# Performance work log

Measured on AMD Instinct MI355X. Metric: run time of the kernel, lower is better.

Reference implementation:

```python
"""Two-layer hybrid bidirectional encoder trunk (interleaved token mixers, DeepNorm post-LN, adaLN conditioning).

Layer i uses token mixer (i mod 2): 0 -> 2-D neighbourhood attention over the 64-wide token grid,
1 -> grouped Fourier token mixing (real part of the 2-D DFT per channel group) + linear map.
Every layer is followed by a gated ConvFFN (depthwise width-3 centred conv before the activation).
Each sub-layer: u = x*(1+scale)+shift ; x <- LayerNorm(alpha*x + (1+gate)*f(u)), with shift/scale/gate
produced from the per-sequence conditioning vector c.

Inputs:  x (BATCH, SEQ, D_MODEL) float32, c (BATCH, D_MODEL) float32, plus parameters.
Output:  (BATCH, SEQ, D_MODEL).
"""
import jax, jax.numpy as jnp
from jax import lax
import numpy as np

D_MODEL = 1024
BATCH = 8
SEQ = 4096
DEPTH = 2

N_MIXERS = 2
GRID_W = 64
NA_HEADS = 16
NA_HEAD_DIM = D_MODEL // NA_HEADS
NA_WIN_ROWS = 8
NA_WIN_COLS = 16
FN_GROUPS = 8
FN_GROUP_DIM = D_MODEL // FN_GROUPS
D_FF = ((8 * D_MODEL // 3 + 127) // 128) * 128
CONV_W = 3
LN_EPS = 1e-5
ALPHA = (2.0 * DEPTH) ** 0.25
BETA = (8.0 * DEPTH) ** -0.25
N_NA_LAYERS = (DEPTH + 1) // 2
N_FN_LAYERS = DEPTH // 2


def layer_norm(x, g, b):
    xf = x.astype(jnp.float32)
    mu = jnp.mean(xf, axis=-1, keepdims=True)
    var = jnp.mean(jnp.square(xf - mu), axis=-1, keepdims=True)
    y = (xf - mu) * lax.rsqrt(var + LN_EPS)
    return (y * g.astype(jnp.float32) + b.astype(jnp.float32)).astype(x.dtype)


def neighborhood_attention(u, w_qkv, rpb, w_o):
    B, S, D = u.shape
    rows = S // GRID_W
    kr = min(NA_WIN_ROWS, rows)
    qkv = jnp.einsum('bsd,de->bse', u, w_qkv)
    q, k, v = jnp.split(qkv, 3, axis=-1)
    grid = lambda t: t.reshape(B, rows, GRID_W, NA_HEADS, NA_HEAD_DIM)
    q = grid(q) * (NA_HEAD_DIM ** -0.5)
    k = grid(k)
    v = grid(v)
    qcol = np.arange(GRID_W)
    col_start = np.clip(qcol - NA_WIN_COLS // 2, 0, GRID_W - NA_WIN_COLS)
    kcol = np.arange(GRID_W)
    col_in = (kcol[None, :] >= col_start[:, None]) & (kcol[None, :] < col_start[:, None] + NA_WIN_COLS)
    dc_idx = np.clip(kcol[None, :] - qcol[:, None] + NA_WIN_COLS - 1, 0, 2 * NA_WIN_COLS - 2)
    row_start = np.clip(np.arange(rows) - kr // 2, 0, rows - kr)
    col_mask = jnp.asarray(col_in)[None, None, :, None, :]

    def one_row(args):
        r, rs = args
        q_r = lax.dynamic_index_in_dim(q, r, axis=1, keepdims=False)
        k_b = lax.dynamic_slice_in_dim(k, rs, kr, axis=1)
        v_b = lax.dynamic_slice_in_dim(v, rs, kr, axis=1)
        s = jnp.einsum('bqhd,bikhd->bhqik', q_r, k_b, preferred_element_type=jnp.float32)
        dr_idx = rs + jnp.arange(kr) - r + NA_WIN_ROWS - 1
        bias = rpb[:, dr_idx[None, :, None], dc_idx[:, None, :]]
        s = s + bias[None].astype(jnp.float32)
        s = jnp.where(col_mask, s, -jnp.inf)
        p = jax.nn.softmax(s.reshape(B, NA_HEADS, GRID_W, kr * GRID_W), axis=-1)
        p = p.reshape(B, NA_HEADS, GRID_W, kr, GRID_W).astype(v_b.dtype)
        return jnp.einsum('bhqik,bikhd->bqhd', p, v_b)

    out = lax.map(one_row, (jnp.arange(rows, dtype=jnp.int32), jnp.asarray(row_start, dtype=jnp.int32)))
    out = jnp.transpose(out, (1, 0, 2, 3, 4)).reshape(B, S, D)
    return jnp.einsum('bsd,de->bse', out, w_o)


def fourier_mix(u, w_o):
    B, S, D = u.shape
    ug = u.astype(jnp.float32).reshape(B, S, FN_GROUPS, FN_GROUP_DIM)
    y = jnp.fft.fftn(ug, axes=(1, 3), norm='ortho').real
    y = y.reshape(B, S, D).astype(u.dtype)
    return jnp.einsum('bsd,de->bse', y, w_o)


def conv_ffn(u, w_up, conv_w, conv_b, w_down):
    S = u.shape[1]
    a, g = jnp.split(jnp.einsum('bsd,df->bsf', u, w_up), 2, axis=-1)
    half = CONV_W // 2
    ap = jnp.pad(a, ((0, 0), (half, half), (0, 0)))
    a = conv_b + sum(ap[:, j:j + S] * conv_w[j] for j in range(CONV_W))
    h = jax.nn.gelu(a) * g
    return jnp.einsum('bsf,fd->bsd', h, w_down)


def setup_inputs(seed: int = 0) -> dict:
    key = jax.random.key(seed)
    ks = jax.random.split(key, 20)
    D, F = D_MODEL, D_FF
    nrm = lambda k, shape, s: jax.random.normal(k, shape, jnp.float32) * s
    x = nrm(ks[0], (BATCH, SEQ, D), 1.0)
    c = nrm(ks[1], (BATCH, D), 1.0)
    ada_w = nrm(ks[2], (DEPTH, D, 6 * D), 0.1 * D ** -0.5)
    ada_b = nrm(ks[3], (DEPTH, 6 * D), 0.01)
    w_qk = nrm(ks[4], (N_NA_LAYERS, D, 2 * D), D ** -0.5)
    w_v = nrm(ks[5], (N_NA_LAYERS, D, D), BETA * D ** -0.5)
    na_w_qkv = jnp.concatenate([w_qk, w_v], axis=-1)
    na_rpb = nrm(ks[6], (N_NA_LAYERS, NA_HEADS, 2 * NA_WIN_ROWS - 1, 2 * NA_WIN_COLS - 1), 0.02)
    na_w_o = nrm(ks[7], (N_NA_LAYERS, D, D), BETA * D ** -0.5)
    fn_w_o = nrm(ks[8], (N_FN_LAYERS, D, D), BETA * D ** -0.5)
    ln1_g = 1.0 + nrm(ks[9], (DEPTH, D), 0.01)
    ln1_b = nrm(ks[10], (DEPTH, D), 0.01)
    ffn_w_up = nrm(ks[11], (DEPTH, D, 2 * F), BETA * D ** -0.5)
    ffn_conv_w = nrm(ks[12], (DEPTH, CONV_W, F), CONV_W ** -0.5)
    ffn_conv_b = nrm(ks[13], (DEPTH, F), 0.01)
    ffn_w_down = nrm(ks[14], (DEPTH, F, D), BETA * F ** -0.5)
    ln2_g = 1.0 + nrm(ks[15], (DEPTH, D), 0.01)
    ln2_b = nrm(ks[16], (DEPTH, D), 0.01)
    return {"x": x, "c": c, "ada_w": ada_w, "ada_b": ada_b,
            "na_w_qkv": na_w_qkv, "na_rpb": na_rpb, "na_w_o": na_w_o, "fn_w_o": fn_w_o,
            "ln1_g": ln1_g, "ln1_b": ln1_b,
            "ffn_w_up": ffn_w_up, "ffn_conv_w": ffn_conv_w, "ffn_conv_b": ffn_conv_b, "ffn_w_down": ffn_w_down,
            "ln2_g": ln2_g, "ln2_b": ln2_b}


def reference(x, c, ada_w, ada_b, na_w_qkv, na_rpb, na_w_o, fn_w_o, ln1_g, ln1_b,
              ffn_w_up, ffn_conv_w, ffn_conv_b, ffn_w_down, ln2_g, ln2_b):
    cs = jax.nn.silu(c)
    for i in range(DEPTH):
        mod = jnp.einsum('bd,de->be', cs, ada_w[i]) + ada_b[i]
        sh1, sc1, g1, sh2, sc2, g2 = jnp.split(mod[:, None, :], 6, axis=-1)
        u = x * (1.0 + sc1) + sh1
        j = i // N_MIXERS
        if i % N_MIXERS == 0:
            y = neighborhood_attention(u, na_w_qkv[j], na_rpb[j], na_w_o[j])
        else:
            y = fourier_mix(u, fn_w_o[j])
        x = layer_norm(ALPHA * x + (1.0 + g1) * y, ln1_g[i], ln1_b[i])
        u = x * (1.0 + sc2) + sh2
        y = conv_ffn(u, ffn_w_up[i], ffn_conv_w[i], ffn_conv_b[i], ffn_w_down[i])
        x = layer_norm(ALPHA * x + (1.0 + g2) * y, ln2_g[i], ln2_b[i])
    return x
```

## Files before the change

### kernel.hip

```cpp
#include <hip/hip_runtime.h>
#include <hip/hip_cooperative_groups.h>
#include <cstdio>
#include <cstdint>
namespace cg = cooperative_groups;

#ifndef MK_ONE_LAUNCH
#define MK_ONE_LAUNCH 1
#endif

namespace pg8 {
#define PG8_LAS __attribute__((address_space(3)))
typedef _Float16 h16;
typedef _Float16 h16x8 __attribute__((ext_vector_type(8)));
typedef _Float16 h16x2 __attribute__((ext_vector_type(2)));
typedef float f32x4 __attribute__((ext_vector_type(4)));
typedef float f32x2 __attribute__((ext_vector_type(2)));
typedef unsigned u32x4 __attribute__((ext_vector_type(4)));
typedef unsigned u32x2 __attribute__((ext_vector_type(2)));
constexpr int BM = 256, BK = 64, HALF = 128, HTB = HALF * BK * 2  , STAGE_BYTES = 8 * HTB, NXCD = 8, WGM = 8;

__host__ __device__ __forceinline__ int lds_byte(int r, int c) { const int st = (r >> 4) * 2 + (c >> 5), rr = r & 15, cc = c & 31, ob = rr * 64 + cc * 2; return st * 1024 + (ob ^ (((ob >> 9) & 1) << 5)); }
__host__ __device__ __forceinline__ void stage_rc(int b, int& R, int& C) { const int st = b / 1024, sb = b % 1024, swz = sb ^ (((sb >> 9) & 1) << 5); R = (st >> 1) * 16 + swz / 64; C = (st & 1) * 32 + (swz % 64) / 2; }
__host__ __device__ __forceinline__ int perm32(int rho) { const int n = rho >> 4, i = rho & 15; return 8 * (i >> 2) + 4 * n + (i & 3); }

// ... 204 lines not shown
            } else {
            PG8_LDB(B0, 0, 0); PG8_SCHED; PG8_LDA(At, 0, 0); PG8_STAGE(PG8_SA(1, 1), a1 + hstepA, voffA);
            PG8_WAIT_L(8); PG8_BAR; PG8_WAIT_L(0); PG8_MMA(0, 0, At, B0); PG8_BAR; PG8_SCHED;
            PG8_LDB(B1, 0, 1); PG8_STAGE(PG8_SB(0, 0), b2, voffB);
            PG8_BAR; PG8_WAIT_L(0); PG8_MMA(0, 1, At, B1); PG8_BAR;
            PG8_LDA(At, 0, 1); PG8_STAGE(PG8_SA(0, 0), a2, voffA);
            PG8_BAR; PG8_WAIT_L(0); PG8_MMA(1, 0, At, B0); PG8_BAR; PG8_SCHED;
            PG8_STAGE(PG8_SB(0, 1), b2 + hstepB, voffB);
            PG8_WAIT_V(6); PG8_BAR; PG8_MMA(1, 1, At, B1); PG8_BAR;
            PG8_LDB(B0, 1, 0); PG8_SCHED; PG8_LDA(At, 1, 0); PG8_STAGE(PG8_SA(0, 1), a2 + hstepA, voffA);
            PG8_WAIT_L(8); PG8_BAR; PG8_WAIT_L(0); PG8_MMA(0, 0, At, B0); PG8_BAR; PG8_SCHED;
            PG8_LDB(B1, 1, 1); PG8_STAGE(PG8_SB(1, 0), b3, voffB);
            PG8_BAR; PG8_WAIT_L(0); PG8_MMA(0, 1, At, B1); PG8_BAR;
            PG8_LDA(At, 1, 1); PG8_STAGE(PG8_SA(1, 0), a3, voffA);
            PG8_BAR; PG8_WAIT_L(0); PG8_MMA(1, 0, At, B0); PG8_BAR; PG8_SCHED;
            PG8_STAGE(PG8_SB(1, 1), b3 + hstepB, voffB);
            PG8_WAIT_V(6); PG8_BAR; PG8_MMA(1, 1, At, B1); PG8_BAR;
            }
        }
        if constexpr (ALIGN_EPI) { if (wr == 0) PG8_BAR; }
        if constexpr (!Epi::AFTER_DRAIN) { E(acc, cur, wr, wc, fr, fq); S.done(cur); }
        if (!has_next) break;
#pragma unroll
        for (int a = 0; a < 2; ++a)
#pragma unroll
            for (int b = 0; b < 2; ++b)
#pragma unroll
                for (int m = 0; m < 4; ++m)
#pragma unroll
                    for (int n = 0; n < 2; ++n) acc[a][b][m][n] = (f32x4){0.f, 0.f, 0.f, 0.f};
        cur = nxt; cA = nA; cB = nB; ++ui;
        if constexpr (ALIGN_EPI) { if (wr == 1) PG8_BAR; }
    }
    PG8_WAIT_V(0);
    if constexpr (!ALIGN_EPI) { if (wr == 0) PG8_BAR; }
    PG8_BAR;
    if constexpr (Epi::AFTER_DRAIN) { E.fused(acc, cur, wr, wc, fr, fq, lds, wid, lane); S.done(cur); }
#undef PG8_SA
#undef PG8_SB
#undef PG8_STAGE
#undef PG8_LDA
#undef PG8_LDB
#undef PG8_MMA
#undef PG8_WAIT_V
#undef PG8_WAIT_L
#undef PG8_BAR
#undef PG8_SCHED
}
}

using pg8::h16; using pg8::h16x8; using pg8::f32x4; using pg8::f32x2; using pg8::u32x4; using pg8::u32x2; using pg8::pk_h2;
#define LAS __attribute__((address_space(3)))
constexpr int NWAVES = 8;
constexpr int D = 1024, BATCH = 8, SEQ = 4096, M = BATCH * SEQ, FF = 2816, NH = 16, HD = 64;
constexpr float LN_EPS = 1e-5f;
constexpr size_t MiB = 1u << 20;
constexpr size_t WS_MOD = 0;
constexpr size_t WS_STATS = 1 * MiB;
constexpr size_t WS_DFT128 = 1 * MiB + 512 * 1024;
constexpr size_t WS_BAR = 1 * MiB + 768 * 1024;
constexpr size_t WS_WQK = 2 * MiB, WS_WV = 6 * MiB, WS_WO = 8 * MiB, WS_FWO = 10 * MiB, WS_WUP0 = 12 * MiB, WS_WUP1 = 23 * MiB, WS_WDN0 = 34 * MiB, WS_WDN1 = 34 * MiB + 5632 * 1024, WS_EDGE = 46 * MiB;
constexpr size_t WS_U = 80 * MiB, WS_ZA = 144 * MiB, WS_BIG = 272 * MiB, WS_END = 464 * MiB;
constexpr size_t WS_QK = WS_BIG, WS_VT = WS_BIG + 128 * MiB, WS_H = WS_BIG, WS_PQT = WS_BIG, WS_F = WS_BIG + 128 * MiB;
static_assert(WS_WDN1 + 5632 * 1024 <= WS_EDGE && WS_EDGE + (size_t)512 * 6 * 2816 * 4 <= WS_U, "ws map");
constexpr int LDS_BYTES = 152 * 1024;
constexpr int ATT_K_OFF = 0, ATT_V_OFF = 73728, ATT_VSTRIDE = 1160, ATT_B_OFF = ATT_V_OFF + 64 * ATT_VSTRIDE;
static_assert(ATT_B_OFF + 2048 <= LDS_BYTES, "lds map");
constexpr int N_PHASES = 18;
#define PROBE_MASK 0
#define PROBE_SYNC 0

struct Args { const float* in[16]; float* out; unsigned char* ws; int ph_lo, ph_hi, coop, pad; };

__device__ __forceinline__ float wave_sum(float v) {
#pragma unroll
    for (int o = 1; o < 64; o <<= 1) v += __shfl_xor(v, o);
    return v;
}
__device__ __forceinline__ int clipi(int v, int lo, int hi) { return v < lo ? lo : (v > hi ? hi : v); }

template <int KIND>
__device__ __forceinline__ void p0_transpose_item(const float* W, int ldw, int col0, int K, int ncols, h16* WT, LAS float* scr, int item, int lane) {
    const int nblk = ncols / 32, kb = item / nblk, nb = item % nblk, k0 = 64 * kb, n0 = 32 * nb;
#pragma unroll 8
    for (int i = 0; i < 32; ++i) { const int kk = 2 * i + (lane >> 5); scr[kk * 33 + (lane & 31)] = W[(size_t)(k0 + kk) * ldw + col0 + n0 + (lane & 31)]; }
    asm volatile("s_waitcnt lgkmcnt(0)" ::: "memory");
    const int c = lane & 7;
#pragma unroll
    for (int j = 0; j < 4; ++j) { const int n = (lane >> 3) + 8 * j; const LAS float* s = scr + (8 * c) * 33 + n;
        u32x4 o; o.x = pk_h2(s[0 * 33], s[1 * 33]); o.y = pk_h2(s[2 * 33], s[3 * 33]); o.z = pk_h2(s[4 * 33], s[5 * 33]); o.w = pk_h2(s[6 * 33], s[7 * 33]);
        int dr = n0 + n;
        if (KIND == 1) { const int f = dr % FF, isg = dr / FF; dr = (f >> 7) * 256 + isg * 128 + (f & 127); }
        *(u32x4*)(WT + (size_t)dr * K + k0 + 8 * c) = o; }
    asm volatile("s_waitcnt lgkmcnt(0)" ::: "memory");
}

template <int MODE, bool PERMROWS = false>
__device__ __forceinline__ void ln_rows(const float* src, const float* gam, const float* bet, const float* modsh, const float* modsc, h16* U, float* stats, float* outf, int G, int wid, int lane) {
    const int gw = blockIdx.x * NWAVES + wid, NGW = G * NWAVES;
    f32x4 gm[4], bt[4];
    if (MODE != 0) {
#pragma unroll
        for (int j = 0; j < 4; ++j) { gm[j] = *((const f32x4*)gam + lane + 64 * j); bt[j] = *((const f32x4*)bet + lane + 64 * j); }
    }
    for (int row = gw; row < M; row += NGW) {
        const int b = row >> 12;
        const f32x4* xr = (const f32x4*)(src + (size_t)row * D) + lane;
        f32x4 v[4];
#pragma unroll
        for (int j = 0; j < 4; ++j) v[j] = xr[64 * j];
        if (MODE != 0) {
            float s = 0.f;
#pragma unroll
            for (int j = 0; j < 4; ++j) s += (v[j].x + v[j].y) + (v[j].z + v[j].w);
            const float mean = wave_sum(s) * (1.f / D); float s2 = 0.f;
#pragma unroll
            for (int j = 0; j < 4; ++j) { v[j] = v[j] - mean; s2 += (v[j].x * v[j].x + v[j].y * v[j].y) + (v[j].z * v[j].z + v[j].w * v[j].w); }
            const float rstd = 1.f / sqrtf(wave_sum(s2) * (1.f / D) + LN_EPS);
            if (MODE == 1 && lane == 0) *(f32x2*)(stats + 2 * row) = (f32x2){mean, rstd};
#pragma unroll
            for (int j = 0; j < 4; ++j) v[j] = v[j] * rstd * gm[j] + bt[j];
        }
        if (MODE == 2) {
            f32x4* o = (f32x4*)(outf + (size_t)row * D) + lane;
#pragma unroll
            for (int j = 0; j < 4; ++j) o[64 * j] = v[j];
        } else {
            const f32x4* sh = (const f32x4*)(modsh + b * 6144) + lane; const f32x4* sc = (const f32x4*)(modsc + b * 6144) + lane;
            const int urow = PERMROWS ? ((row & ~4095) | ((row & 63) << 6) | ((row >> 6) & 63)) : row;
            u32x2* o8 = (u32x2*)(U + (size_t)urow * D) + lane;
#pragma unroll
            for (int j = 0; j < 4; ++j) { const f32x4 t = v[j] * (sc[64 * j] + 1.0f) + sh[64 * j]; u32x2 w; w.x = pk_h2(t.x, t.y); w.y = pk_h2(t.z, t.w); o8[64 * j] = w; }
        }
    }
}

__device__ __forceinline__ void ffn_fixup(const float* edge, const float* cw, const float* cb, h16* H, int G) {
    const int total = 512 * 2 * (FF / 4);
    int tid = threadIdx.x; asm volatile("" : "+v"(tid));
    for (int it = blockIdx.x * 512 + tid; it < total; it += G * 512) {
        const int f4 = it % (FF / 4), rest = it / (FF / 4), which = rest & 1, blk = rest >> 1, f = 4 * f4;
        const float* eb = edge + (size_t)blk * 6 * FF + f;
        f32x4 p, a, q, g; const f32x4 z4 = (f32x4){0.f, 0.f, 0.f, 0.f};
        if (which == 0) { p = ((blk & 63) == 0) ? z4 : *(const f32x4*)(eb - 6 * FF + 3 * FF); a = *(const f32x4*)(eb); q = *(const f32x4*)(eb + FF); g = *(const f32x4*)(eb + 4 * FF); }
        else { p = *(const f32x4*)(eb + 2 * FF); a = *(const f32x4*)(eb + 3 * FF); q = ((blk & 63) == 63) ? z4 : *(const f32x4*)(eb + 6 * FF); g = *(const f32x4*)(eb + 5 * FF); }
        const f32x4 w0 = *(const f32x4*)(cw + f), w1 = *(const f32x4*)(cw + FF + f), w2 = *(const f32x4*)(cw + 2 * FF + f), bb = *(const f32x4*)(cb + f);
        const f32x4 v = bb + w0 * p + w1 * a + w2 * q;
        const int row = blk * 64 + (which ? 63 : 0);
        u32x2 w; w.x = pk_h2(pg8::gelu_tanh(v.x) * g.x, pg8::gelu_tanh(v.y) * g.y); w.y = pk_h2(pg8::gelu_tanh(v.z) * g.z, pg8::gelu_tanh(v.w) * g.w);
        *(u32x2*)(H + (size_t)row * FF + f) = w;
    }
}

__device__ __forceinline__ void attn_phase(LAS unsigned char* lds, const h16* QK, const h16* VT, const float* rpb, h16* AO, int G, int tid, int wid, int lane) {
    LAS unsigned char* Kl = lds + ATT_K_OFF; LAS unsigned char* Vl = lds + ATT_V_OFF; LAS float* Bl = (LAS float*)(lds + ATT_B_OFF);
    const int l15 = lane & 15, fq = lane >> 4;
    for (int uid = blockIdx.x; uid < BATCH * NH * 32; uid += G) {
        const int rp = uid & 31, h = (uid >> 5) & 15, b = uid >> 9;
        const int r0 = 2 * rp, ulo = clipi(r0 - 4, 0, 56), uhi = clipi(r0 - 3, 0, 56) + 7, nrows = uhi - ulo + 1;
        {
            const h16* kg = QK + (size_t)(b * SEQ + ulo * 64) * 2048 + 1024 + h * 64;
            const h16* vg = VT + (size_t)(h * 64) * M + b * SEQ + ulo * 64;
            u32x4 kv[9];
#pragma unroll
            for (int it = 0; it < 9; ++it) { const int c = tid + 512 * it, tok = c >> 3, ch = c & 7;
                if (tok < nrows * 64) kv[it] = *(const u32x4*)(kg + (size_t)tok * 2048 + ch * 8); }
            if (tid < 465) Bl[tid] = rpb[h * 465 + tid];
#pragma unroll
            for (int it = 0; it < 9; ++it) { const int c = tid + 512 * it, tok = c >> 3, ch = c & 7;
                if (tok < nrows * 64) *(LAS u32x4*)(Kl + tok * 128 + ((ch ^ ((tok >> 1) & 7)) * 16)) = kv[it]; }
            asm volatile("" ::: "memory");
#pragma unroll
            for (int it = 0; it < 9; ++it) { const int c = tid + 512 * it, d = c / 72, ch = c % 72;
                if (ch < nrows * 8) kv[it] = *(const u32x4*)(vg + (size_t)d * M + ch * 8); }
#pragma unroll
            for (int it = 0; it < 9; ++it) { const int c = tid + 512 * it, d = c / 72, ch = c % 72;
                if (ch < nrows * 8) { LAS u32x2* p = (LAS u32x2*)(Vl + d * ATT_VSTRIDE + ch * 16); p[0] = (u32x2){kv[it].x, kv[it].y}; p[1] = (u32x2){kv[it].z, kv[it].w}; } }
        }
        __syncthreads();
        {
            const int qr = r0 + (wid >> 2), qcb = wid & 3, rs = clipi(qr - 4, 0, 56), srow0 = rs - ulo;
            const int cq = qcb * 16 + l15, cs = clipi(cq - 8, 0, 48);
            const h16* qp = QK + (size_t)(b * SEQ + qr * 64 + cq) * 2048 + h * 64 + fq * 8;
            const h16x8 q0 = *(const h16x8*)qp, q1 = *(const h16x8*)(qp + 32);
            float mx = -INFINITY;
#pragma unroll
            for (int i = 0; i < 8; ++i) {
#pragma unroll
                for (int t = 0; t < 3; ++t) {
                    const int kcb = qcb - 1 + t;
                    if (kcb >= 0 && kcb <= 3) {
                        const int tok = (srow0 + i) * 64 + kcb * 16 + l15, sw = (tok >> 1) & 7;
                        const LAS unsigned char* kp = Kl + tok * 128;
                        const h16x8 k0 = *(const LAS h16x8*)(kp + ((fq ^ sw) * 16)), k1 = *(const LAS h16x8*)(kp + (((4 + fq) ^ sw) * 16));
                        f32x4 a = (f32x4){0.f, 0.f, 0.f, 0.f};
                        a = __builtin_amdgcn_mfma_f32_16x16x32_f16(k0, q0, a, 0, 0, 0);
                        a = __builtin_amdgcn_mfma_f32_16x16x32_f16(k1, q1, a, 0, 0, 0);
                        const LAS float* brow = Bl + (rs + i - qr + 7) * 31;
#pragma unroll
                        for (int j = 0; j < 4; ++j) { const int kc = kcb * 16 + 4 * fq + j; const bool ok = (kc >= cs) && (kc < cs + 16); const int dc = clipi(kc - cq + 15, 0, 30);
                            const float v = ok ? a[j] + brow[dc] : -INFINITY; mx = fmaxf(mx, v); }
                    }
                }
                asm volatile("" ::: "memory");
            }
            mx = fmaxf(mx, __shfl_xor(mx, 16)); mx = fmaxf(mx, __shfl_xor(mx, 32));
            const float mb = mx * 1.44269504089f; float sum = 0.f;
            f32x4 o[4];
#pragma unroll
            for (int db = 0; db < 4; ++db) o[db] = (f32x4){0.f, 0.f, 0.f, 0.f};
#pragma unroll
            for (int i2 = 0; i2 < 4; ++i2) {
#pragma unroll
                for (int t = 0; t < 3; ++t) {
                    const int kcb = qcb - 1 + t;
                    if (kcb >= 0 && kcb <= 3) {
                        h16x8 p;
#pragma unroll
                        for (int e = 0; e < 2; ++e) {
                            const int i = 2 * i2 + e;
                            const int tok = (srow0 + i) * 64 + kcb * 16 + l15, sw = (tok >> 1) & 7;
                            const LAS unsigned char* kp = Kl + tok * 128;
                            const h16x8 k0 = *(const LAS h16x8*)(kp + ((fq ^ sw) * 16)), k1 = *(const LAS h16x8*)(kp + (((4 + fq) ^ sw) * 16));
                            f32x4 a = (f32x4){0.f, 0.f, 0.f, 0.f};
                            a = __builtin_amdgcn_mfma_f32_16x16x32_f16(k0, q0, a, 0, 0, 0);
                            a = __builtin_amdgcn_mfma_f32_16x16x32_f16(k1, q1, a, 0, 0, 0);
                            const LAS float* brow = Bl + (rs + i - qr + 7) * 31;
#pragma unroll
                            for (int j = 0; j < 4; ++j) { const int kc = kcb * 16 + 4 * fq + j; const bool ok = (kc >= cs) && (kc < cs + 16); const int dc = clipi(kc - cq + 15, 0, 30);
                                const float v = ok ? a[j] + brow[dc] : -INFINITY; const float pe = __builtin_amdgcn_exp2f(v * 1.44269504089f - mb); sum += pe; p[4 * e + j] = (h16)pe; }
                        }
                        const int tok0 = (srow0 + 2 * i2) * 64 + kcb * 16 + 4 * fq;
#pragma unroll
                        for (int db = 0; db < 4; ++db) {
                            const LAS unsigned char* vp = Vl + (db * 16 + l15) * ATT_VSTRIDE + tok0 * 2;
                            const u32x2 lo = *(const LAS u32x2*)vp, hi = *(const LAS u32x2*)(vp + 128);
                            const u32x4 vw = (u32x4){lo.x, lo.y, hi.x, hi.y};
                            o[db] = __builtin_amdgcn_mfma_f32_16x16x32_f16(__builtin_bit_cast(h16x8, vw), p, o[db], 0, 0, 0);
                        }
                    }
                    asm volatile("" ::: "memory");
                }
            }
            sum += __shfl_xor(sum, 16); sum += __shfl_xor(sum, 32);
            const float inv = 1.0f / sum;
            h16* op = AO + (size_t)(b * SEQ + qr * 64 + cq) * D + h * 64 + 4 * fq;
#pragma unroll
            for (int db = 0; db < 4; ++db) { const f32x4 v = o[db] * inv; u32x2 w; w.x = pk_h2(v.x, v.y); w.y = pk_h2(v.z, v.w); *(u32x2*)(op + db * 16) = w; }
        }
        __syncthreads();
    }
}

#define XB_TMO      128
#define XB_XCNT(j)  (256  + 64 * (j))
#define XB_XSUB(j)  (1280 + 64 * (j))
#define XB_XGEN(j)  (2304 + 64 * (j))
#define XB_TOP      3328
#define XB_TOPGEN   3392
#define XCD_BAR_WORDS 3456
#define XB_SPIN_CAP (1u << 18)

__device__ __forceinline__ unsigned xb_ld(unsigned* p)              { return __hip_atomic_load(p, __ATOMIC_RELAXED, __HIP_MEMORY_SCOPE_AGENT); }
__device__ __forceinline__ unsigned xb_add(unsigned* p, unsigned v) { return __hip_atomic_fetch_add(p, v, __ATOMIC_RELAXED, __HIP_MEMORY_SCOPE_AGENT); }
__device__ __forceinline__ unsigned xb_xcc_id() { return (unsigned)__builtin_amdgcn_s_getreg((3 << 11) | 20) & 0xFu; }
#define XB_SPIN(cond, bar) do { unsigned _sp = 0; while (cond) { __builtin_amdgcn_s_sleep(1); \
    if ((++_sp & 255u) == 0u) { if (xb_ld(&(bar)[XB_TMO])) break; if (_sp > XB_SPIN_CAP) { atomicAdd(&(bar)[XB_TMO], 1u); break; } } } } while (0)

struct XcdBarrier {
    unsigned* bar; unsigned x;
    volatile LAS unsigned* st;
};

__device__ __forceinline__ XcdBarrier xcd_barrier_post(unsigned* bar, volatile LAS unsigned* st) {
    XcdBarrier b; b.bar = bar; b.x = xb_xcc_id(); b.st = st;
    if (threadIdx.x == 0) (void)xb_add(&bar[XB_XCNT(b.x)], 1u);
    return b;
}
__device__ __forceinline__ void xcd_barrier_complete(unsigned* bar, unsigned x, unsigned& nloc, unsigned& nx) {
    const unsigned G = gridDim.x * gridDim.y * gridDim.z;
    unsigned sum, cnt, mine, sp = 0u;
    for (;;) {
        sum = 0u; cnt = 0u; mine = 0u;
#pragma unroll
        for (unsigned j = 0; j < 16; ++j) { const unsigned c = xb_ld(&bar[XB_XCNT(j)]); sum += c; cnt += (c > 0u) ? 1u : 0u; mine = (j == x) ? c : mine; }
        if (sum == G) break;
        __builtin_amdgcn_s_sleep(1);
        if ((++sp & 255u) == 0u) { if (xb_ld(&bar[XB_TMO])) break; if (sp > XB_SPIN_CAP) { atomicAdd(&bar[XB_TMO], 1u); break; } }
    }
    nloc = mine > 0u ? mine : 1u; nx = cnt > 0u ? cnt : 1u;
}

__device__ __forceinline__ void xcd_barrier(const XcdBarrier& b) {
    asm volatile("s_waitcnt vmcnt(0)" ::: "memory");
    __syncthreads();
    if (threadIdx.x == 0) {
        unsigned* bar = b.bar;
        __builtin_amdgcn_s_waitcnt(0);
        unsigned nloc = b.st[0], nx = b.st[1];
        if (nloc == 0u) { xcd_barrier_complete(bar, b.x, nloc, nx); b.st[0] = nloc; b.st[1] = nx; }
        const unsigned old = xb_add(&bar[XB_XSUB(b.x)], 1u);
        const unsigned gen = old / nloc;
        if (old + 1u == (gen + 1u) * nloc) {
            __builtin_amdgcn_fence(__ATOMIC_RELEASE, "agent");
            asm volatile("s_waitcnt vmcnt(0)" ::: "memory");
            const unsigned og = xb_add(&bar[XB_TOP], 1u);
            const unsigned tg = og / nx;
            if (og + 1u == (tg + 1u) * nx) xb_add(&bar[XB_TOPGEN], 1u);
            else XB_SPIN(xb_ld(&bar[XB_TOPGEN]) == tg, bar);
            __builtin_amdgcn_fence(__ATOMIC_ACQUIRE, "agent");
            xb_add(&bar[XB_XGEN(b.x)], 1u);
            asm volatile("s_waitcnt vmcnt(0)" ::: "memory");
        } else {
            XB_SPIN(xb_ld(&bar[XB_XGEN(b.x)]) == gen, bar);
            __builtin_amdgcn_fence(__ATOMIC_ACQUIRE, "agent");
            asm volatile("s_waitcnt vmcnt(0)" ::: "memory");
        }
    }
    __syncthreads();
}


constexpr int DF_TW_OFF = 0, DF_OM_OFF = 32768, DF_PHI_OFF = 65536, DF_OUT_OFF = 81920, DF_OUT_ROW = 136;
static_assert(DF_OUT_OFF + 8 * 64 * DF_OUT_ROW <= LDS_BYTES, "dft lds map");
__device__ __forceinline__ void dft2d_phase(LAS unsigned char* lds, const h16* PQT, h16* Y, int G, int tid, int wid, int lane) {
    LAS f32x2* TW = (LAS f32x2*)(lds + DF_TW_OFF);
    LAS unsigned char* OmL = lds + DF_OM_OFF;
    LAS unsigned char* Ol = lds + DF_OUT_OFF;
    const int n = lane & 15, kq = lane >> 4;
    for (int i = tid; i < 4096; i += 512) { float sn, cs; sincospif((float)i * (1.0f / 2048.0f), &sn, &cs); TW[i] = (f32x2){cs, sn}; }
    __syncthreads();
    for (int f = wid; f < 32; f += NWAVES) {
        const int nt = f >> 2, ks = f & 3, p = 16 * (nt >> 1) + n, rip = nt & 1, ri = ks >> 1;
        h16x8 v;
#pragma unroll
        for (int e = 0; e < 8; ++e) { const int a = 32 * (ks & 1) + 8 * kq + e; const f32x2 t = TW[((p * a) & 63) * 64];
            const float val = (rip == ri) ? t.x : (rip == 0 ? t.y : -t.y);
            v[e] = (h16)(val * 0.125f); }
        *(LAS h16x8*)(OmL + (f * 64 + lane) * 16) = v;
    }
    LAS unsigned char* PhL = lds + DF_PHI_OFF;
    for (int f = wid; f < 16; f += NWAVES) {
        const int qt = f >> 2, ks2 = f & 3, q = 16 * qt + n;
        h16x8 v;
#pragma unroll
        for (int e = 0; e < 8; ++e) { const int c = 32 * (ks2 & 1) + 16 * (e >> 2) + 4 * kq + (e & 3); const f32x2 t = TW[((q * c) & 63) * 64];
            v[e] = (h16)(((ks2 >> 1) ? t.y : t.x) * 0.125f); }
        *(LAS h16x8*)(PhL + (f * 64 + lane) * 16) = v;
    }
    __syncthreads();
    for (int it = blockIdx.x; it < 1024; it += G) {
        int cb = it;
        if (G == 256) { const int bx = it & 255, i = it >> 8, x = bx & 7, y = bx >> 3; cb = (x * 16 + (y >> 3) * 4 + i) * 8 + (y & 7); }
        const int b = cb >> 7, ch = (cb & 127) * 8 + wid;
        const h16* zp = PQT + (size_t)(b * 1024 + ch) * 8192 + n * 64 + 8 * kq;
        h16x8 zt[4][4];
#pragma unroll
        for (int ct = 0; ct < 4; ++ct)
#pragma unroll
            for (int ks = 0; ks < 4; ++ks) zt[ct][ks] = *(const h16x8*)(zp + (ks >> 1) * 4096 + ct * 1024 + (ks & 1) * 32);
#pragma unroll
        for (int pt = 0; pt < 4; ++pt) {
            f32x4 aR[4], aI[4];
#pragma unroll
            for (int ct = 0; ct < 4; ++ct) { aR[ct] = (f32x4){0.f, 0.f, 0.f, 0.f}; aI[ct] = (f32x4){0.f, 0.f, 0.f, 0.f}; }
#pragma unroll
            for (int ks = 0; ks < 4; ++ks) {
                const h16x8 bR = *(const LAS h16x8*)(OmL + (((2 * pt) * 4 + ks) * 64 + lane) * 16), bI = *(const LAS h16x8*)(OmL + (((2 * pt + 1) * 4 + ks) * 64 + lane) * 16);
#pragma unroll
                for (int ct = 0; ct < 4; ++ct) { aR[ct] = __builtin_amdgcn_mfma_f32_16x16x32_f16(zt[ct][ks], bR, aR[ct], 0, 0, 0); aI[ct] = __builtin_amdgcn_mfma_f32_16x16x32_f16(zt[ct][ks], bI, aI[ct], 0, 0, 0); }
            }
            const int p = 16 * pt + n;
            h16x8 tpR[2], tpI[2];
#pragma unroll
            for (int ct = 0; ct < 4; ++ct)
#pragma unroll
                for (int j = 0; j < 4; ++j) { const int c = 16 * ct + 4 * kq + j; const f32x2 t = TW[(c * p) & 4095];
                    const float tr = aR[ct][j], ti = aI[ct][j];
                    tpR[ct >> 1][4 * (ct & 1) + j] = (h16)(tr * t.x + ti * t.y); tpI[ct >> 1][4 * (ct & 1) + j] = (h16)(ti * t.x - tr * t.y); }
#pragma unroll
            for (int qt = 0; qt < 4; ++qt) {
                f32x4 d = (f32x4){0.f, 0.f, 0.f, 0.f};
                const LAS h16x8* ph = (const LAS h16x8*)(PhL + ((qt * 4) * 64 + lane) * 16);
                d = __builtin_amdgcn_mfma_f32_16x16x32_f16(tpR[0], ph[0], d, 0, 0, 0);
                d = __builtin_amdgcn_mfma_f32_16x16x32_f16(tpR[1], ph[64], d, 0, 0, 0);
                d = __builtin_amdgcn_mfma_f32_16x16x32_f16(tpI[0], ph[128], d, 0, 0, 0);
                d = __builtin_amdgcn_mfma_f32_16x16x32_f16(tpI[1], ph[192], d, 0, 0, 0);
                u32x2 w; w.x = pk_h2(d[0], d[1]); w.y = pk_h2(d[2], d[3]);
                *(LAS u32x2*)(Ol + (wid * 64 + 16 * qt + n) * DF_OUT_ROW + (16 * pt + 4 * kq) * 2) = w;
            }
            asm volatile("" ::: "memory");
        }
        __syncthreads();
        {
            h16* yb = Y + (size_t)(b * SEQ) * D + (cb & 127) * 8;
#pragma unroll
            for (int r = 0; r < 8; ++r) {
                const int k = tid + 512 * r, q = k >> 6, p = k & 63;
                unsigned short hv[8];
#pragma unroll
                for (int w = 0; w < 8; ++w) hv[w] = *(const LAS unsigned short*)(Ol + (w * 64 + q) * DF_OUT_ROW + p * 2);
                u32x4 o; o.x = hv[0] | ((unsigned)hv[1] << 16); o.y = hv[2] | ((unsigned)hv[3] << 16); o.z = hv[4] | ((unsigned)hv[5] << 16); o.w = hv[6] | ((unsigned)hv[7] << 16);
                *(u32x4*)(yb + (size_t)k * D) = o;
            }
// ... 172 lines not shown
```

Before: 2.380 ms.

## Stream neighbourhood-attention K/V rows through a ring buffer with online softmax

Attention work units become runs of 16 consecutive row-pairs per (batch, head). K/V rows go into a 9-slot circular LDS buffer, so each step loads only the newly needed rows and prefetches them, plus the next Q, during compute. The two-pass softmax that recomputed QK^T is replaced by a single-pass online softmax with running max rescaling. This removes redundant K/V reloads and duplicate QK MFMAs, but cuts the number of parallel work units to 256 and adds a second barrier per step.

```diff
diff --git a/kernel.hip b/kernel.hip
--- a/kernel.hip
+++ b/kernel.hip
@@ -380,104 +380,107 @@
     }
 }
 
+__device__ __forceinline__ void attn_stage_row(LAS unsigned char* Kl, LAS unsigned char* Vl, int row, int st_tok, int st_ch, const u32x4& kv, const u32x4& vv) {
+    const int slot = row % 9;
+    *(LAS u32x4*)(Kl + slot * 8192 + st_tok * 128 + ((st_ch ^ ((st_tok >> 1) & 7)) * 16)) = kv;
+    LAS u32x2* p = (LAS u32x2*)(Vl + st_tok * ATT_VSTRIDE + slot * 128 + st_ch * 16); p[0] = (u32x2){vv.x, vv.y}; p[1] = (u32x2){vv.z, vv.w};
+}
 __device__ __forceinline__ void attn_phase(LAS unsigned char* lds, const h16* QK, const h16* VT, const float* rpb, h16* AO, int G, int tid, int wid, int lane) {
     LAS unsigned char* Kl = lds + ATT_K_OFF; LAS unsigned char* Vl = lds + ATT_V_OFF; LAS float* Bl = (LAS float*)(lds + ATT_B_OFF);
-    const int l15 = lane & 15, fq = lane >> 4;
-    for (int uid = blockIdx.x; uid < BATCH * NH * 32; uid += G) {
-        const int rp = uid & 31, h = (uid >> 5) & 15, b = uid >> 9;
-        const int r0 = 2 * rp, ulo = clipi(r0 - 4, 0, 56), uhi = clipi(r0 - 3, 0, 56) + 7, nrows = uhi - ulo + 1;
-        {
-            const h16* kg = QK + (size_t)(b * SEQ + ulo * 64) * 2048 + 1024 + h * 64;
-            const h16* vg = VT + (size_t)(h * 64) * M + b * SEQ + ulo * 64;
-            u32x4 kv[9];
-#pragma unroll
-            for (int it = 0; it < 9; ++it) { const int c = tid + 512 * it, tok = c >> 3, ch = c & 7;
-                if (tok < nrows * 64) kv[it] = *(const u32x4*)(kg + (size_t)tok * 2048 + ch * 8); }
-            if (tid < 465) Bl[tid] = rpb[h * 465 + tid];
-#pragma unroll
-            for (int it = 0; it < 9; ++it) { const int c = tid + 512 * it, tok = c >> 3, ch = c & 7;
-                if (tok < nrows * 64) *(LAS u32x4*)(Kl + tok * 128 + ((ch ^ ((tok >> 1) & 7)) * 16)) = kv[it]; }
-            asm volatile("" ::: "memory");
-#pragma unroll
-            for (int it = 0; it < 9; ++it) { const int c = tid + 512 * it, d = c / 72, ch = c % 72;
-                if (ch < nrows * 8) kv[it] = *(const u32x4*)(vg + (size_t)d * M + ch * 8); }
-#pragma unroll
-            for (int it = 0; it < 9; ++it) { const int c = tid + 512 * it, d = c / 72, ch = c % 72;
-                if (ch < nrows * 8) { LAS u32x2* p = (LAS u32x2*)(Vl + d * ATT_VSTRIDE + ch * 16); p[0] = (u32x2){kv[it].x, kv[it].y}; p[1] = (u32x2){kv[it].z, kv[it].w}; } }
-        }
+    const int l15 = lane & 15, fq = lane >> 4, qcb = wid & 3, qro = wid >> 2;
+    const int cq = qcb * 16 + l15, cs = clipi(cq - 8, 0, 48);
+    const int st_tok = tid >> 3, st_ch = tid & 7;
+    const float L2E = 1.44269504089f;
+    for (int run = blockIdx.x; run < 256; run += G) {
+        const int bh = run >> 1, b = bh >> 4, h = bh & 15, rp0 = (run & 1) * 16;
+        const h16* kbase = QK + (size_t)(b * SEQ + st_tok) * 2048 + 1024 + h * 64 + st_ch * 8;
+        const h16* vbase = VT + (size_t)(h * 64 + st_tok) * M + b * SEQ + st_ch * 8;
+        const h16* qbase = QK + (size_t)(b * SEQ + cq) * 2048 + h * 64 + fq * 8;
         __syncthreads();
-        {
-            const int qr = r0 + (wid >> 2), qcb = wid & 3, rs = clipi(qr - 4, 0, 56), srow0 = rs - ulo;
-            const int cq = qcb * 16 + l15, cs = clipi(cq - 8, 0, 48);
-            const h16* qp = QK + (size_t)(b * SEQ + qr * 64 + cq) * 2048 + h * 64 + fq * 8;
-            const h16x8 q0 = *(const h16x8*)qp, q1 = *(const h16x8*)(qp + 32);
-            float mx = -INFINITY;
-#pragma unroll
-            for (int i = 0; i < 8; ++i) {
-#pragma unroll
-                for (int t = 0; t < 3; ++t) {
-                    const int kcb = qcb - 1 + t;
-                    if (kcb >= 0 && kcb <= 3) {
-                        const int tok = (srow0 + i) * 64 + kcb * 16 + l15, sw = (tok >> 1) & 7;
-                        const LAS unsigned char* kp = Kl + tok * 128;
+        if (tid < 465) Bl[tid] = rpb[h * 465 + tid];
+        int prev_uhi;
+        {   const int r0 = 2 * rp0, ulo = clipi(r0 - 4, 0, 56), uhi = clipi(r0 - 3, 0, 56) + 7;
+#pragma unroll 3
+            for (int row = ulo; row <= uhi; ++row) { const u32x4 kv = *(const u32x4*)(kbase + (size_t)row * 64 * 2048), vv = *(const u32x4*)(vbase + row * 64); attn_stage_row(Kl, Vl, row, st_tok, st_ch, kv, vv); }
+            prev_uhi = uhi; }
+        h16x8 nq0 = *(const h16x8*)(qbase + (size_t)(2 * rp0 + qro) * 64 * 2048), nq1 = *(const h16x8*)(qbase + (size_t)(2 * rp0 + qro) * 64 * 2048 + 32);
+        u32x4 nk[2], nv[2]; int nrow0 = 0, nnew = 0;
+#pragma unroll 1
+        for (int sidx = 0; sidx < 16; ++sidx) {
+            const int rp = rp0 + sidx, r0 = 2 * rp;
+            if (sidx > 0) { __syncthreads();
+                if (nnew > 0) attn_stage_row(Kl, Vl, nrow0, st_tok, st_ch, nk[0], nv[0]);
+                if (nnew > 1) attn_stage_row(Kl, Vl, nrow0 + 1, st_tok, st_ch, nk[1], nv[1]); }
+            __syncthreads();
+            const h16x8 q0 = nq0, q1 = nq1;
+            if (sidx + 1 < 16) {
+                const int n_r0 = r0 + 2, n_uhi = clipi(n_r0 - 3, 0, 56) + 7;
+                nrow0 = prev_uhi + 1; nnew = n_uhi - prev_uhi; prev_uhi = n_uhi;
+                if (nnew > 0) { nk[0] = *(const u32x4*)(kbase + (size_t)nrow0 * 64 * 2048); nv[0] = *(const u32x4*)(vbase + nrow0 * 64); }
+                if (nnew > 1) { nk[1] = *(const u32x4*)(kbase + (size_t)(nrow0 + 1) * 64 * 2048); nv[1] = *(const u32x4*)(vbase + (nrow0 + 1) * 64); }
+                nq0 = *(const h16x8*)(qbase + (size_t)(n_r0 + qro) * 64 * 2048); nq1 = *(const h16x8*)(qbase + (size_t)(n_r0 + qro) * 64 * 2048 + 32);
+            }
+            const int qr = r0 + qro, rs = clipi(qr - 4, 0, 56);
+            const int slot0 = rs % 9;
+            float mrun = -INFINITY, lsum = 0.f;
+            f32x4 o[4];
+#pragma unroll
+            for (int db = 0; db < 4; ++db) o[db] = (f32x4){0.f, 0.f, 0.f, 0.f};
+#pragma unroll
+            for (int i2 = 0; i2 < 4; ++i2) {
+                int slotv[2];
+                f32x4 sc[2][3];
+                float mloc = -INFINITY;
+#pragma unroll
+                for (int e = 0; e < 2; ++e) {
+                    const int i = 2 * i2 + e; int sl = slot0 + i; sl = sl >= 9 ? sl - 9 : sl; slotv[e] = sl;
+                    const LAS float* brow = Bl + (rs + i - qr + 7) * 31;
+#pragma unroll
+                    for (int t = 0; t < 3; ++t) {
+                        const int kcbr = qcb - 1 + t, kcb = clipi(kcbr, 0, 3); const bool tv = (kcbr == kcb);
+                        const int tok = kcb * 16 + l15, sw = (tok >> 1) & 7;
+                        const LAS unsigned char* kp = Kl + sl * 8192 + tok * 128;
                         const h16x8 k0 = *(const LAS h16x8*)(kp + ((fq ^ sw) * 16)), k1 = *(const LAS h16x8*)(kp + (((4 + fq) ^ sw) * 16));
                         f32x4 a = (f32x4){0.f, 0.f, 0.f, 0.f};
                         a = __builtin_amdgcn_mfma_f32_16x16x32_f16(k0, q0, a, 0, 0, 0);
                         a = __builtin_amdgcn_mfma_f32_16x16x32_f16(k1, q1, a, 0, 0, 0);
-                        const LAS float* brow = Bl + (rs + i - qr + 7) * 31;
-#pragma unroll
-                        for (int j = 0; j < 4; ++j) { const int kc = kcb * 16 + 4 * fq + j; const bool ok = (kc >= cs) && (kc < cs + 16); const int dc = clipi(kc - cq + 15, 0, 30);
-                            const float v = ok ? a[j] + brow[dc] : -INFINITY; mx = fmaxf(mx, v); }
+#pragma unroll
+                        for (int j = 0; j < 4; ++j) { const int kc = kcb * 16 + 4 * fq + j; const bool ok = tv && (kc >= cs) && (kc < cs + 16); const int dc = clipi(kc - cq + 15, 0, 30);
+                            const float bv = brow[dc]; const float v = (a[j] + bv) + (ok ? 0.f : -INFINITY); a[j] = v; mloc = fmaxf(mloc, v); }
+                        sc[e][t] = a;
                     }
                 }
-                asm volatile("" ::: "memory");
-            }
-            mx = fmaxf(mx, __shfl_xor(mx, 16)); mx = fmaxf(mx, __shfl_xor(mx, 32));
-            const float mb = mx * 1.44269504089f; float sum = 0.f;
-            f32x4 o[4];
-#pragma unroll
-            for (int db = 0; db < 4; ++db) o[db] = (f32x4){0.f, 0.f, 0.f, 0.f};
-#pragma unroll
-            for (int i2 = 0; i2 < 4; ++i2) {
+                mloc = fmaxf(mloc, __shfl_xor(mloc, 16)); mloc = fmaxf(mloc, __shfl_xor(mloc, 32));
+                const float mnew = fmaxf(mrun, mloc), alpha = __builtin_amdgcn_exp2f((mrun - mnew) * L2E), mb = mnew * L2E;
+                mrun = mnew; lsum *= alpha;
+#pragma unroll
+                for (int db = 0; db < 4; ++db) o[db] = o[db] * alpha;
 #pragma unroll
                 for (int t = 0; t < 3; ++t) {
-                    const int kcb = qcb - 1 + t;
-                    if (kcb >= 0 && kcb <= 3) {
-                        h16x8 p;
-#pragma unroll
-                        for (int e = 0; e < 2; ++e) {
-                            const int i = 2 * i2 + e;
-                            const int tok = (srow0 + i) * 64 + kcb * 16 + l15, sw = (tok >> 1) & 7;
-                            const LAS unsigned char* kp = Kl + tok * 128;
-                            const h16x8 k0 = *(const LAS h16x8*)(kp + ((fq ^ sw) * 16)), k1 = *(const LAS h16x8*)(kp + (((4 + fq) ^ sw) * 16));
-                            f32x4 a = (f32x4){0.f, 0.f, 0.f, 0.f};
-                            a = __builtin_amdgcn_mfma_f32_16x16x32_f16(k0, q0, a, 0, 0, 0);
-                            a = __builtin_amdgcn_mfma_f32_16x16x32_f16(k1, q1, a, 0, 0, 0);
-                            const LAS float* brow = Bl + (rs + i - qr + 7) * 31;
-#pragma unroll
-                            for (int j = 0; j < 4; ++j) { const int kc = kcb * 16 + 4 * fq + j; const bool ok = (kc >= cs) && (kc < cs + 16); const int dc = clipi(kc - cq + 15, 0, 30);
-                                const float v = ok ? a[j] + brow[dc] : -INFINITY; const float pe = __builtin_amdgcn_exp2f(v * 1.44269504089f - mb); sum += pe; p[4 * e + j] = (h16)pe; }
-                        }
-                        const int tok0 = (srow0 + 2 * i2) * 64 + kcb * 16 + 4 * fq;
-#pragma unroll
-                        for (int db = 0; db < 4; ++db) {
-                            const LAS unsigned char* vp = Vl + (db * 16 + l15) * ATT_VSTRIDE + tok0 * 2;
-                            const u32x2 lo = *(const LAS u32x2*)vp, hi = *(const LAS u32x2*)(vp + 128);
-                            const u32x4 vw = (u32x4){lo.x, lo.y, hi.x, hi.y};
-                            o[db] = __builtin_amdgcn_mfma_f32_16x16x32_f16(__builtin_bit_cast(h16x8, vw), p, o[db], 0, 0, 0);
-                        }
+                    const int kcb = clipi(qcb - 1 + t, 0, 3);
+                    h16x8 p;
+#pragma unroll
+                    for (int e = 0; e < 2; ++e)
+#pragma unroll
+                        for (int j = 0; j < 4; ++j) { const float pe = __builtin_amdgcn_exp2f(sc[e][t][j] * L2E - mb); lsum += pe; p[4 * e + j] = (h16)pe; }
+                    const int tofs = (kcb * 16 + 4 * fq) * 2;
+#pragma unroll
+                    for (int db = 0; db < 4; ++db) {
+                        const LAS unsigned char* vp = Vl + (db * 16 + l15) * ATT_VSTRIDE + tofs;
+                        const u32x2 lo = *(const LAS u32x2*)(vp + slotv[0] * 128), hi = *(const LAS u32x2*)(vp + slotv[1] * 128);
+                        const u32x4 vw = (u32x4){lo.x, lo.y, hi.x, hi.y};
+                        o[db] = __builtin_amdgcn_mfma_f32_16x16x32_f16(__builtin_bit_cast(h16x8, vw), p, o[db], 0, 0, 0);
                     }
-                    asm volatile("" ::: "memory");
                 }
             }
-            sum += __shfl_xor(sum, 16); sum += __shfl_xor(sum, 32);
-            const float inv = 1.0f / sum;
+            lsum += __shfl_xor(lsum, 16); lsum += __shfl_xor(lsum, 32);
+            const float inv = 1.0f / lsum;
             h16* op = AO + (size_t)(b * SEQ + qr * 64 + cq) * D + h * 64 + 4 * fq;
 #pragma unroll
             for (int db = 0; db < 4; ++db) { const f32x4 v = o[db] * inv; u32x2 w; w.x = pk_h2(v.x, v.y); w.y = pk_h2(v.z, v.w); *(u32x2*)(op + db * 16) = w; }
         }
-        __syncthreads();
-    }
+    }
+    __syncthreads();
 }
 
 #define XB_TMO      128
```

Result: faster. 2.208 ms (-7.2%).
